# Kernel optimization log

Hardware: AMD Instinct MI355X
Metric: run time of the kernel (lower is better)

The kernel has to match this reference:

```python
"""Hybrid streaming-encoder trunk: 4 interleaved layers with sandwich RMSNorm.

Even layers use a short gated convolution mixer (LFM2 style). Odd layers use a chunked
gMLP spatial-gating mixer. Every layer also has a 4-head cross-attention into 256 memory
tokens. Each layer's single combined input projection is partitioned into
[mixer paths | memory-attention queries | SiLU gate]. The mixer output and the memory
read are concatenated, multiplied by SiLU(gate), passed through one output projection,
post-normed, and added to the residual.

Inputs:  x (BATCH, SEQ, D_MODEL), mem (BATCH, 256, D_MODEL), plus the parameters.
Output:  (BATCH, SEQ, D_MODEL)
"""
import jax, jax.numpy as jnp
from jax import lax

D_MODEL = 4096
BATCH = 1
SEQ = 16384
DEPTH = 4

N_MIXERS = 2
N_MEM = 256
MIX_WIDTH = D_MODEL
MEM_HEADS = 4
MEM_WIDTH = MIX_WIDTH // 4
MEM_HEAD_DIM = MEM_WIDTH // MEM_HEADS
BRANCH_WIDTH = MIX_WIDTH - MEM_WIDTH
CONV_WIDTH = 3
GMLP_BLOCK = 128
GMLP_GROUPS = 8
GMLP_GROUP_DIM = BRANCH_WIDTH // GMLP_GROUPS
CONV_IN_WIDTH = 3 * BRANCH_WIDTH + MEM_WIDTH + MIX_WIDTH
GMLP_IN_WIDTH = 2 * BRANCH_WIDTH + MEM_WIDTH + MIX_WIDTH
N_CONV_LAYERS = (DEPTH + 1) // 2
N_GMLP_LAYERS = DEPTH // 2
RMS_EPS = 1e-6
LN_EPS = 1e-5


def rms_norm(x, g):
    xf = x.astype(jnp.float32)
    y = xf * lax.rsqrt(jnp.mean(xf * xf, axis=-1, keepdims=True) + RMS_EPS)
    return (y * g.astype(jnp.float32)).astype(x.dtype)


def layer_norm(x, g, b):
    xf = x.astype(jnp.float32)
    mu = jnp.mean(xf, axis=-1, keepdims=True)
    xc = xf - mu
    y = xc * lax.rsqrt(jnp.mean(xc * xc, axis=-1, keepdims=True) + LN_EPS)
    return (y * g.astype(jnp.float32) + b.astype(jnp.float32)).astype(x.dtype)


def memory_attention(q, mem, mem_g, w_kv):
    b, s, _ = q.shape
    m = mem.shape[1]
    kv = rms_norm(mem, mem_g) @ w_kv
    k, v = jnp.split(kv, 2, axis=-1)
    q = q.reshape(b, s, MEM_HEADS, MEM_HEAD_DIM)
    k = k.reshape(b, m, MEM_HEADS, MEM_HEAD_DIM)
    v = v.reshape(b, m, MEM_HEADS, MEM_HEAD_DIM)
    scores = jnp.einsum('bshd,bmhd->bhsm', q, k).astype(jnp.float32) * (MEM_HEAD_DIM ** -0.5)
    p = jax.nn.softmax(scores, axis=-1).astype(v.dtype)
    o = jnp.einsum('bhsm,bmhd->bshd', p, v)
    return o.reshape(b, s, MEM_WIDTH)


def causal_short_conv(h, w):
    s = h.shape[1]
    hp = jnp.pad(h, ((0, 0), (CONV_WIDTH - 1, 0), (0, 0)))
    out = hp[:, 0:s] * w[0]
    for k in range(1, CONV_WIDTH):
        out = out + hp[:, k:k + s] * w[k]
    return out


def conv_branch(paths, w_conv):
    b_gate, c_gate, h = jnp.split(paths, 3, axis=-1)
    return b_gate * causal_short_conv(c_gate * h, w_conv)


def gmlp_branch(paths, ln_g, ln_b, w_s, b_s):
    z = jax.nn.gelu(paths)
    u, v = jnp.split(z, 2, axis=-1)
    v = layer_norm(v, ln_g, ln_b)
    b, s, _ = v.shape
    n_blocks = s // GMLP_BLOCK
    v = v.reshape(b, n_blocks, GMLP_BLOCK, GMLP_GROUPS, GMLP_GROUP_DIM)
    mask = jnp.tril(jnp.ones((GMLP_BLOCK, GMLP_BLOCK), dtype=bool))
    w = jnp.where(mask[None], w_s, jnp.zeros_like(w_s))
    f = jnp.einsum('gts,bnsgd->bntgd', w, v) + jnp.transpose(b_s)[None, None, :, :, None]
    return u * f.reshape(b, s, BRANCH_WIDTH)


def setup_inputs(seed: int = 0) -> dict:
    key = jax.random.key(seed)
    ks = jax.random.split(key, 16)
    f32 = jnp.float32
    x = jax.random.normal(ks[0], (BATCH, SEQ, D_MODEL), f32)
    mem = jax.random.normal(ks[1], (BATCH, N_MEM, D_MODEL), f32)
    pre_norm_g = 1.0 + 0.1 * jax.random.normal(ks[2], (DEPTH, D_MODEL), f32)
    post_norm_g = 1.0 + 0.1 * jax.random.normal(ks[3], (DEPTH, D_MODEL), f32)
    mem_norm_g = 1.0 + 0.1 * jax.random.normal(ks[4], (DEPTH, D_MODEL), f32)
    w_mem_kv = jax.random.normal(ks[5], (DEPTH, D_MODEL, 2 * MEM_WIDTH), f32) * D_MODEL ** -0.5
    w_out = jax.random.normal(ks[6], (DEPTH, MIX_WIDTH, D_MODEL), f32) * MIX_WIDTH ** -0.5
    conv_w_in = jax.random.normal(ks[7], (N_CONV_LAYERS, D_MODEL, CONV_IN_WIDTH), f32) * D_MODEL ** -0.5
    conv_w = jax.random.normal(ks[8], (N_CONV_LAYERS, CONV_WIDTH, BRANCH_WIDTH), f32) * CONV_WIDTH ** -0.5
    gmlp_w_in = jax.random.normal(ks[9], (N_GMLP_LAYERS, D_MODEL, GMLP_IN_WIDTH), f32) * D_MODEL ** -0.5
    gmlp_ln_g = 1.0 + 0.1 * jax.random.normal(ks[10], (N_GMLP_LAYERS, BRANCH_WIDTH), f32)
    gmlp_ln_b = 0.02 * jax.random.normal(ks[11], (N_GMLP_LAYERS, BRANCH_WIDTH), f32)
    gmlp_w_s = jax.random.normal(ks[12], (N_GMLP_LAYERS, GMLP_GROUPS, GMLP_BLOCK, GMLP_BLOCK), f32) * GMLP_BLOCK ** -0.5
    gmlp_b_s = 1.0 + 0.1 * jax.random.normal(ks[13], (N_GMLP_LAYERS, GMLP_GROUPS, GMLP_BLOCK), f32)
    return {"x": x, "mem": mem, "pre_norm_g": pre_norm_g, "post_norm_g": post_norm_g,
            "mem_norm_g": mem_norm_g, "w_mem_kv": w_mem_kv, "w_out": w_out,
            "conv_w_in": conv_w_in, "conv_w": conv_w, "gmlp_w_in": gmlp_w_in,
            "gmlp_ln_g": gmlp_ln_g, "gmlp_ln_b": gmlp_ln_b, "gmlp_w_s": gmlp_w_s,
            "gmlp_b_s": gmlp_b_s}


def reference(x, mem, pre_norm_g, post_norm_g, mem_norm_g, w_mem_kv, w_out,
              conv_w_in, conv_w, gmlp_w_in, gmlp_ln_g, gmlp_ln_b, gmlp_w_s, gmlp_b_s):
    for i in range(DEPTH):
        h = rms_norm(x, pre_norm_g[i])
        j = i // N_MIXERS
        if i % N_MIXERS == 0:
            proj = h @ conv_w_in[j]
            paths, q, z = jnp.split(proj, [3 * BRANCH_WIDTH, 3 * BRANCH_WIDTH + MEM_WIDTH], axis=-1)
            branch = conv_branch(paths, conv_w[j])
        else:
            proj = h @ gmlp_w_in[j]
            paths, q, z = jnp.split(proj, [2 * BRANCH_WIDTH, 2 * BRANCH_WIDTH + MEM_WIDTH], axis=-1)
            branch = gmlp_branch(paths, gmlp_ln_g[j], gmlp_ln_b[j], gmlp_w_s[j], gmlp_b_s[j])
        mem_out = memory_attention(q, mem, mem_norm_g[i], w_mem_kv[i])
        y = jnp.concatenate([branch, mem_out], axis=-1) * jax.nn.silu(z)
        y = y @ w_out[i]
        x = x + rms_norm(y, post_norm_g[i])
    return x
```

## Files before the change

kernel.hip:

```cpp
#include <hip/hip_runtime.h>
#include <cstdio>
#include <cstdint>
namespace pg8 {
#define PG8_LAS __attribute__((address_space(3)))
typedef unsigned short bf16_t;
typedef short bf16x8 __attribute__((ext_vector_type(8)));
typedef float f32x4 __attribute__((ext_vector_type(4)));
typedef unsigned u32x4 __attribute__((ext_vector_type(4)));
constexpr int BM = 256, BK = 64, HALF = 128, HTB = HALF * BK * 2  , STAGE_BYTES = 8 * HTB, NXCD = 8, WGM = 8;

__host__ __device__ __forceinline__ int lds_byte(int r, int c) { const int st = (r >> 4) * 2 + (c >> 5), rr = r & 15, cc = c & 31, ob = rr * 64 + cc * 2; return st * 1024 + (ob ^ (((ob >> 9) & 1) << 5)); }
__host__ __device__ __forceinline__ void stage_rc(int b, int& R, int& C) { const int st = b / 1024, sb = b % 1024, swz = sb ^ (((sb >> 9) & 1) << 5); R = (st >> 1) * 16 + swz / 64; C = (st & 1) * 32 + (swz % 64) / 2; }
__host__ __device__ __forceinline__ int perm32(int rho) { const int n = rho >> 4, i = rho & 15; return 8 * (i >> 2) + 4 * n + (i & 3); }

struct Unit { int pm, pn; };
struct Gemm { const bf16_t* A; const bf16_t* Bt; int M, N, K; };

struct StaticOrder {
    int nM, nN, nwg, G, c;
    __host__ __device__ void init(int M, int N, int G_, int c_) { nM = M / BM; nN = N / BM; nwg = nM * nN; G = G_; c = c_; }
    __host__ __device__ bool next(int i, Unit& u) const {
        const long L = (long)i * G + c; if (L >= nwg) return false;
        int wgid = (int)L; { const int q = nwg / NXCD, r = nwg % NXCD, xcd = wgid % NXCD, off = wgid / NXCD; wgid = (xcd < r ? xcd * (q + 1) : r * (q + 1) + (xcd - r) * q) + off; }
        const int nig = WGM * nN, gid = wgid / nig, fm = gid * WGM, gsz = (nM - fm) < WGM ? (nM - fm) : WGM;
// ... 433 lines not shown
    for (int j = 0; j < 4; ++j) { const int n = (lane >> 3) + 8 * j; const LAS float* s = scr + (8 * c) * 33 + (perm ? pg8::perm32(n) : n);
        v4u o; o.x = pk2(s[0 * 33] * g0[0], s[1 * 33] * g0[1]); o.y = pk2(s[2 * 33] * g0[2], s[3 * 33] * g0[3]); o.z = pk2(s[4 * 33] * g1[0], s[5 * 33] * g1[1]); o.w = pk2(s[6 * 33] * g1[2], s[7 * 33] * g1[3]);
        *(v4u*)(WT + (size_t)(slot0 + n) * DM + k0 + 8 * c) = o; }
    LDS_WAIT(); asm volatile("" ::: "memory");
}
__device__ __forceinline__ void row_to_bf16(const float* xr, float* rms_out  , bf16* nrow, int lane) {
    f32x4 v[16]; float ss = 0.f;
#pragma unroll
    for (int i = 0; i < 8; ++i) { const int col = 512 * i + 8 * lane; const f32x4 a = *(const f32x4*)(xr + col), b = *(const f32x4*)(xr + col + 4); v[2 * i] = a; v[2 * i + 1] = b;
        ss += (a[0] * a[0] + a[1] * a[1]) + (a[2] * a[2] + a[3] * a[3]) + (b[0] * b[0] + b[1] * b[1]) + (b[2] * b[2] + b[3] * b[3]); }
    ss = wave_sum(ss);
    const float rms = sqrtf(ss * (1.0f / DM) + RMS_EPS), rs = 1.0f / rms;
    if (rms_out && lane == 0) *rms_out = rms;
#pragma unroll
    for (int i = 0; i < 8; ++i) { const int col = 512 * i + 8 * lane; const f32x4 a = v[2 * i], b = v[2 * i + 1];
        v4u n; n.x = pk2(a[0] * rs, a[1] * rs); n.y = pk2(a[2] * rs, a[3] * rs); n.z = pk2(b[0] * rs, b[1] * rs); n.w = pk2(b[2] * rs, b[3] * rs); *(v4u*)(nrow + col) = n; }
}

struct Args { const float* in[14]; float* out; unsigned char* ws; int ph_lo, ph_hi; };

constexpr int I_KV = 64 * (NKV / 32), I_OUT = 64 * (DM / 32), I_CONV = 64 * (NIN_CONV / 32), I_GMLP = 64 * (NIN_GMLP / 32);
constexpr int NITEMS = 4 * I_KV + 4 * I_OUT + 2 * I_CONV + 2 * I_GMLP;
__device__ __forceinline__ void p0_item(const Args& a, unsigned char* ws, LAS float* scr, int it, int lane) {
    const float* pre_g = a.in[2]; const float* mem_g = a.in[4]; const float* w_kv = a.in[5]; const float* w_out = a.in[6]; const float* conv_w_in = a.in[7]; const float* gmlp_w_in = a.in[9];
    int r = it; const float* W; const float* gk; bf16* WT; int N, ng, type;
    if (r < 4 * I_KV) { const int l = r / I_KV; r -= l * I_KV; W = w_kv + (size_t)l * DM * NKV; N = NKV; ng = NKV / 32; type = 2; gk = mem_g + l * DM; WT = (bf16*)(ws + WS_WKV) + (size_t)l * NKV * DM; }
    else { r -= 4 * I_KV;
        if (r < 4 * I_OUT) { const int l = r / I_OUT; r -= l * I_OUT; W = w_out + (size_t)l * DM * DM; N = DM; ng = DM / 32; type = 2; gk = nullptr; WT = (bf16*)(ws + WS_WOUT) + (size_t)l * DM * DM; }
        else { r -= 4 * I_OUT;
            if (r < 2 * I_CONV) { const int j = r / I_CONV; r -= j * I_CONV; W = conv_w_in + (size_t)j * DM * NIN_CONV; N = NIN_CONV; ng = NIN_CONV / 32; type = 0; gk = pre_g + (2 * j) * DM; WT = (bf16*)(ws + WS_WIN + (j ? WIN_OFF2 : WIN_OFF0)); }
            else { r -= 2 * I_CONV; const int j = r / I_GMLP; r -= j * I_GMLP; W = gmlp_w_in + (size_t)j * DM * NIN_GMLP; N = NIN_GMLP; ng = NIN_GMLP / 32; type = 1; gk = pre_g + (2 * j + 1) * DM; WT = (bf16*)(ws + WS_WIN + (j ? WIN_OFF3 : WIN_OFF1)); } } }
    const int kb = r / ng, gi = r - kb * ng;
    int sa, sb; bool perm = true;
    if (type == 0) src_conv(gi, sa, sb, perm); else { sa = (type == 1) ? src32_gmlp(gi) : 32 * gi; sb = sa + 16; }
    cvt_item(W, N, sa, sb, perm, gk, WT, 32 * gi, 64 * kb, scr, lane);
}
__device__ __forceinline__ void p0a_convert(const Args& a, unsigned char* ws, LAS unsigned char* lds, int gw, int NGW, int wave, int lane) {
    LAS float* scr = (LAS float*)(lds + wave * 16384);
    for (int it = gw; it < 4 * I_KV; it += NGW) p0_item(a, ws, scr, it, lane);
    for (int m = gw; m < NMEM; m += NGW) row_to_bf16(a.in[1] + (size_t)m * DM, nullptr, (bf16*)(ws + WS_MEMB) + (size_t)m * DM, lane);
}
constexpr int CW_Q0 = 96;
__device__ __forceinline__ void p0b_convert(const Args& a, unsigned char* ws, LAS unsigned char* lds, int gw, int NGW, int wave, int lane) {
    LAS float* scr = (LAS float*)(lds + wave * 16384);
    unsigned* q = (unsigned*)(ws + WS_CTL) + CW_Q0;
    for (;;) { unsigned b = 0u; if (lane == 0) b = __hip_atomic_fetch_add(q, 16u, __ATOMIC_RELAXED, __HIP_MEMORY_SCOPE_AGENT);
        const int base = 4 * I_KV + (int)__builtin_amdgcn_readfirstlane(b); if (base >= NITEMS) break;
        for (int i = 0; i < 16; ++i) if (base + i < NITEMS) p0_item(a, ws, scr, base + i, lane); }
    for (int m = gw; m < SEQ; m += NGW) row_to_bf16(a.in[0] + (size_t)m * DM, (float*)(ws + WS_RSTD) + m, (bf16*)(ws + WS_HN) + (size_t)m * DM, lane);
}

constexpr int AT_LD = 264;
static_assert(256 * AT_LD * 2 <= MISC_OFF, "attention LDS map");
__device__ __forceinline__ void attn_stage(const bf16* src, size_t row_pitch, LAS unsigned char* lds, int tid_in) {
    int tid = tid_in; asm volatile("" : "+v"(tid));
    const bf16* g = src + (size_t)(tid >> 5) * row_pitch + 8 * (tid & 31);
    LAS unsigned char* l = lds + (tid >> 5) * (AT_LD * 2) + 16 * (tid & 31);
    v4u r[16];
#pragma unroll
    for (int it = 0; it < 16; ++it) r[it] = *(const v4u*)(g + (size_t)(16 * it) * row_pitch);
#pragma unroll
    for (int it = 0; it < 16; ++it) *(LAS v4u*)(l + it * (16 * AT_LD * 2)) = r[it];
}
__device__ __forceinline__ void attn_wg(const bf16* Q, const bf16* SZ, const bf16* Kl, const bf16* VTl, bf16* Y, int pb, int h, LAS unsigned char* lds, int tid) {
    const int lane = tid & 63, wave = __builtin_amdgcn_readfirstlane(tid >> 6), fr = lane & 15, fq = lane >> 4;
    const int t0 = 256 * pb + 32 * wave;
    attn_stage(Kl + HDIM * h, MEMW, lds, tid);
    const bf16* qp0 = Q + (size_t)(t0 + fr) * MEMW + HDIM * h + 8 * fq; const bf16* qp1 = qp0 + (size_t)16 * MEMW;
    bf16x8 qa = *(const bf16x8*)qp0, qb = *(const bf16x8*)qp1, qa1 = *(const bf16x8*)(qp0 + 32), qb1 = *(const bf16x8*)(qp1 + 32), qa2 = *(const bf16x8*)(qp0 + 64), qb2 = *(const bf16x8*)(qp1 + 64);
    __syncthreads();
    const LAS bf16* lrow = (const LAS bf16*)lds + (8 * (fr >> 2) + (fr & 3)) * AT_LD + 8 * fq;
    f32x4 s[2][16];
#pragma unroll
    for (int i = 0; i < 16; ++i) { s[0][i] = (f32x4){0.f, 0.f, 0.f, 0.f}; s[1][i] = s[0][i]; }
#pragma unroll 1
    for (int ks = 0; ks < 8; ++ks) {
        const int kn = (ks < 5) ? ks + 3 : 7; const bf16x8 qan = *(const bf16x8*)(qp0 + 32 * kn), qbn = *(const bf16x8*)(qp1 + 32 * kn);
#pragma unroll
        for (int g = 0; g < 8; ++g)
#pragma unroll
            for (int e = 0; e < 2; ++e) { const bf16x8 kf = *(const LAS bf16x8*)(lrow + (32 * g + 4 * e) * AT_LD + 32 * ks);
                s[0][2 * g + e] = __builtin_amdgcn_mfma_f32_16x16x32_bf16(kf, qa, s[0][2 * g + e], 0, 0, 0); s[1][2 * g + e] = __builtin_amdgcn_mfma_f32_16x16x32_bf16(kf, qb, s[1][2 * g + e], 0, 0, 0); }
        qa = qa1; qb = qb1; qa1 = qa2; qb1 = qb2; qa2 = qan; qb2 = qbn; }
    float inv[2]; bf16x8 pf[2][8];
#pragma unroll
    for (int tg = 0; tg < 2; ++tg) { float mx = s[tg][0][0];
#pragma unroll
        for (int i = 0; i < 16; ++i)
#pragma unroll
            for (int j = 0; j < 4; ++j) mx = fmaxf(mx, s[tg][i][j]);
        mx = fmaxf(mx, __shfl_xor(mx, 16)); mx = fmaxf(mx, __shfl_xor(mx, 32));
        float sum = 0.f; const float mxl = mx * 1.44269504f;
#pragma unroll
        for (int i = 0; i < 16; ++i)
#pragma unroll
            for (int j = 0; j < 4; ++j) { const float p = __builtin_amdgcn_exp2f(s[tg][i][j] * 1.44269504f - mxl); s[tg][i][j] = p; sum += p; }
        sum += __shfl_xor(sum, 16); sum += __shfl_xor(sum, 32); inv[tg] = 1.0f / sum;
#pragma unroll
        for (int g = 0; g < 8; ++g) { v4u w; w.x = pk2(s[tg][2 * g][0], s[tg][2 * g][1]); w.y = pk2(s[tg][2 * g][2], s[tg][2 * g][3]); w.z = pk2(s[tg][2 * g + 1][0], s[tg][2 * g + 1][1]); w.w = pk2(s[tg][2 * g + 1][2], s[tg][2 * g + 1][3]);
            pf[tg][g] = __builtin_bit_cast(bf16x8, w); } }
    __syncthreads();
    attn_stage(VTl + (size_t)HDIM * h * NMEM, NMEM, lds, tid);
    __syncthreads();
    const bf16* szp0 = SZ + (size_t)(t0 + fr) * MEMW + HDIM * h + 8 * fq; const bf16* szp1 = szp0 + (size_t)16 * MEMW;
    v4u z0 = *(const v4u*)szp0, z1 = *(const v4u*)szp1;
#pragma unroll 1
    for (int db2 = 0; db2 < 8; ++db2) { f32x4 o[2][2];
        const int dn = (db2 < 7) ? db2 + 1 : 7; const v4u z0n = *(const v4u*)(szp0 + 32 * dn), z1n = *(const v4u*)(szp1 + 32 * dn);
#pragma unroll
        for (int tg = 0; tg < 2; ++tg) { o[tg][0] = (f32x4){0.f, 0.f, 0.f, 0.f}; o[tg][1] = o[tg][0]; }
#pragma unroll
        for (int ks2 = 0; ks2 < 8; ++ks2)
#pragma unroll
            for (int e = 0; e < 2; ++e) { const bf16x8 vf = *(const LAS bf16x8*)(lrow + (32 * db2 + 4 * e) * AT_LD + 32 * ks2);
                o[0][e] = __builtin_amdgcn_mfma_f32_16x16x32_bf16(vf, pf[0][ks2], o[0][e], 0, 0, 0); o[1][e] = __builtin_amdgcn_mfma_f32_16x16x32_bf16(vf, pf[1][ks2], o[1][e], 0, 0, 0); }
#pragma unroll
        for (int tg = 0; tg < 2; ++tg) { const size_t t = (size_t)(t0 + 16 * tg + fr); const int col = HDIM * h + 32 * db2 + 8 * fq; const float iv = inv[tg];
            const v4u z = tg ? z1 : z0;
            v4u w; w.x = pk2(o[tg][0][0] * iv * bflo(z.x), o[tg][0][1] * iv * bfhi(z.x)); w.y = pk2(o[tg][0][2] * iv * bflo(z.y), o[tg][0][3] * iv * bfhi(z.y));
            w.z = pk2(o[tg][1][0] * iv * bflo(z.z), o[tg][1][1] * iv * bfhi(z.z)); w.w = pk2(o[tg][1][2] * iv * bflo(z.w), o[tg][1][3] * iv * bfhi(z.w));
            *(v4u*)(Y + t * DM + BRW + col) = w; }
        z0 = z0n; z1 = z1n; }
    __syncthreads();
}

constexpr int CONV_ROWS = 16;
__device__ __forceinline__ void conv_rows(const bf16* GZ, const bf16* CH, const float* cw  , bf16* Y, int t0, int cs, int lane) {
    const int c = 512 * cs + 8 * lane;
    const int th = (t0 >= 2) ? t0 - 2 : 0; const float hz = (t0 >= 2) ? 1.f : 0.f;
    v4u uc[CONV_ROWS + 2], ug[CONV_ROWS];
    uc[0] = *(const v4u*)(CH + (size_t)th * BRW + c); uc[1] = *(const v4u*)(CH + (size_t)(th + 1) * BRW + c);
#pragma unroll
    for (int r = 0; r < CONV_ROWS; ++r) { uc[r + 2] = *(const v4u*)(CH + (size_t)(t0 + r) * BRW + c); ug[r] = *(const v4u*)(GZ + (size_t)(t0 + r) * BRW + c); }
    float w0[8], w1[8], w2[8], p2[8], p1[8];
    { const f32x4 a = *(const f32x4*)(cw + c), b = *(const f32x4*)(cw + c + 4), d = *(const f32x4*)(cw + BRW + c), e = *(const f32x4*)(cw + BRW + c + 4), f = *(const f32x4*)(cw + 2 * BRW + c), g = *(const f32x4*)(cw + 2 * BRW + c + 4);
#pragma unroll
      for (int i = 0; i < 4; ++i) { w0[i] = a[i]; w0[4 + i] = b[i]; w1[i] = d[i]; w1[4 + i] = e[i]; w2[i] = f[i]; w2[4 + i] = g[i]; } }
    p2[0] = bflo(uc[0].x) * hz; p2[1] = bfhi(uc[0].x) * hz; p2[2] = bflo(uc[0].y) * hz; p2[3] = bfhi(uc[0].y) * hz; p2[4] = bflo(uc[0].z) * hz; p2[5] = bfhi(uc[0].z) * hz; p2[6] = bflo(uc[0].w) * hz; p2[7] = bfhi(uc[0].w) * hz;
    p1[0] = bflo(uc[1].x) * hz; p1[1] = bfhi(uc[1].x) * hz; p1[2] = bflo(uc[1].y) * hz; p1[3] = bfhi(uc[1].y) * hz; p1[4] = bflo(uc[1].z) * hz; p1[5] = bfhi(uc[1].z) * hz; p1[6] = bflo(uc[1].w) * hz; p1[7] = bfhi(uc[1].w) * hz;
#pragma unroll
    for (int r = 0; r < CONV_ROWS; ++r) { const v4u u = uc[r + 2], q = ug[r];
        float cu[8], gz[8], o[8];
        cu[0] = bflo(u.x); cu[1] = bfhi(u.x); cu[2] = bflo(u.y); cu[3] = bfhi(u.y); cu[4] = bflo(u.z); cu[5] = bfhi(u.z); cu[6] = bflo(u.w); cu[7] = bfhi(u.w);
        gz[0] = bflo(q.x); gz[1] = bfhi(q.x); gz[2] = bflo(q.y); gz[3] = bfhi(q.y); gz[4] = bflo(q.z); gz[5] = bfhi(q.z); gz[6] = bflo(q.w); gz[7] = bfhi(q.w);
#pragma unroll
        for (int i = 0; i < 8; ++i) { o[i] = gz[i] * (w0[i] * p2[i] + w1[i] * p1[i] + w2[i] * cu[i]); p2[i] = p1[i]; p1[i] = cu[i]; }
        v4u w; w.x = pk2(o[0], o[1]); w.y = pk2(o[2], o[3]); w.z = pk2(o[4], o[5]); w.w = pk2(o[6], o[7]);
        *(v4u*)(Y + (size_t)(t0 + r) * DM + c) = w; }
}

constexpr int SP_LD = 136;
constexpr int SP_WL = 0, SP_VTL = 128 * SP_LD * 2, SP_MU = SP_VTL + 384 * SP_LD * 2, SP_RS = SP_MU + 512, SP_END = SP_RS + 512;
static_assert(SP_END <= MISC_OFF, "spatial LDS map");
__device__ __forceinline__ void spatial_unit(const bf16* VG, const bf16* UZ, const float* vst, const float* Wg, const float* bsg, const float* lng, const float* lnb, bf16* Y, int nb, int g, LAS unsigned char* lds, int tid) {
    LAS bf16* WL = (LAS bf16*)(lds + SP_WL); LAS bf16* VTL = (LAS bf16*)(lds + SP_VTL); LAS float* MU = (LAS float*)(lds + SP_MU); LAS float* RS = (LAS float*)(lds + SP_RS);
    const int lane = tid & 63, wave = __builtin_amdgcn_readfirstlane(tid >> 6), fr = lane & 15, fq = lane >> 4;
    { const int row = tid >> 2, part = tid & 3; const float* q = vst + (size_t)(128 * nb + row) * 96 + 24 * part; float s1 = 0.f, s2 = 0.f;
        f32x4 pq[6];
#pragma unroll
        for (int k = 0; k < 6; ++k) pq[k] = *(const f32x4*)(q + 4 * k);
#pragma unroll
        for (int k = 0; k < 6; ++k) { s1 += pq[k][0] + pq[k][2]; s2 += pq[k][1] + pq[k][3]; }
        s1 += __shfl_xor(s1, 1); s1 += __shfl_xor(s1, 2); s2 += __shfl_xor(s2, 1); s2 += __shfl_xor(s2, 2);
        if (part == 0) { const float mu = s1 * (1.0f / BRW), var = s2 * (1.0f / BRW) - mu * mu; MU[row] = mu; RS[row] = 1.0f / sqrtf(var + LNORM_EPS); } }
    { const int t = tid >> 2, s0 = (tid & 3) * 32;
#pragma unroll
        for (int q = 0; q < 4; ++q) { const int sb = s0 + 8 * q; const f32x4 a = *(const f32x4*)(Wg + t * 128 + sb), b = *(const f32x4*)(Wg + t * 128 + sb + 4);
            float v[8] = {a[0], a[1], a[2], a[3], b[0], b[1], b[2], b[3]};
#pragma unroll
            for (int e = 0; e < 8; ++e) v[e] = (sb + e <= t) ? v[e] : 0.f;
            v4u o; o.x = pk2(v[0], v[1]); o.y = pk2(v[2], v[3]); o.z = pk2(v[4], v[5]); o.w = pk2(v[6], v[7]);
            *(LAS v4u*)(WL + t * SP_LD + sb) = o; } }
    __syncthreads();
    { const int s = (lane & 31) + 32 * (wave & 3); const float mu = MU[s], rs = RS[s];
#pragma unroll
        for (int it = 0; it < 12; ++it) { const int c = 8 * ((lane >> 5) + 2 * (wave >> 2) + 4 * it);
            const v4u u = *(const v4u*)(VG + (size_t)(128 * nb + s) * BRW + 384 * g + c);
            const f32x4 g0 = *(const f32x4*)(lng + 384 * g + c), g1 = *(const f32x4*)(lng + 384 * g + c + 4), b0 = *(const f32x4*)(lnb + 384 * g + c), b1 = *(const f32x4*)(lnb + 384 * g + c + 4);
            float v[8] = {bflo(u.x), bfhi(u.x), bflo(u.y), bfhi(u.y), bflo(u.z), bfhi(u.z), bflo(u.w), bfhi(u.w)};
#pragma unroll
            for (int e = 0; e < 8; ++e) { const float gg = e < 4 ? g0[e & 3] : g1[e & 3], bb = e < 4 ? b0[e & 3] : b1[e & 3]; VTL[(c + e) * SP_LD + s] = (bf16)f2bf((v[e] - mu) * rs * gg + bb); } } }
    __syncthreads();
    const int th = wave >> 2, d0w = 96 * (wave & 3);
    f32x4 acc[4][3][2];
#pragma unroll
    for (int i = 0; i < 4; ++i)
#pragma unroll
        for (int dp = 0; dp < 3; ++dp) { acc[i][dp][0] = (f32x4){0.f, 0.f, 0.f, 0.f}; acc[i][dp][1] = (f32x4){0.f, 0.f, 0.f, 0.f}; }
#pragma unroll
    for (int i = 0; i < 4; ++i) { const int tb = th ? ((i == 0) ? 1 : (i == 1) ? 2 : (i == 2) ? 5 : 6) : ((i == 0) ? 0 : (i == 1) ? 3 : (i == 2) ? 4 : 7); const int kmax = tb >> 1;
#pragma unroll
        for (int ks = 0; ks < 4; ++ks) if (ks <= kmax) {
            const bf16x8 bw = *(const LAS bf16x8*)(WL + (16 * tb + fr) * SP_LD + 32 * ks + 8 * fq);
#pragma unroll
            for (int dp = 0; dp < 3; ++dp)
#pragma unroll
                for (int e = 0; e < 2; ++e) { const bf16x8 av = *(const LAS bf16x8*)(VTL + (d0w + 32 * dp + 8 * (fr >> 2) + 4 * e + (fr & 3)) * SP_LD + 32 * ks + 8 * fq);
                    acc[i][dp][e] = __builtin_amdgcn_mfma_f32_16x16x32_bf16(av, bw, acc[i][dp][e], 0, 0, 0); } } }
#pragma unroll
    for (int i = 0; i < 4; ++i) { const int tb = th ? ((i == 0) ? 1 : (i == 1) ? 2 : (i == 2) ? 5 : 6) : ((i == 0) ? 0 : (i == 1) ? 3 : (i == 2) ? 4 : 7);
        const int tl = 16 * tb + fr; const float bs = bsg[tl]; const size_t row = (size_t)(128 * nb + tl);
#pragma unroll
        for (int dp = 0; dp < 3; ++dp) { const int d = 384 * g + d0w + 32 * dp + 8 * fq; const v4u u = *(const v4u*)(UZ + row * BRW + d);
            const f32x4 f0 = acc[i][dp][0] + bs, f1 = acc[i][dp][1] + bs;
            v4u w; w.x = pk2(bflo(u.x) * f0[0], bfhi(u.x) * f0[1]); w.y = pk2(bflo(u.y) * f0[2], bfhi(u.y) * f0[3]); w.z = pk2(bflo(u.z) * f1[0], bfhi(u.z) * f1[1]); w.w = pk2(bflo(u.w) * f1[2], bfhi(u.w) * f1[3]);
            *(v4u*)(Y + row * DM + d) = w; } }
    __syncthreads();
}

__device__ __forceinline__ void p4_rows(const bf16* YO, const float* yss, const float* gpost, bf16* HN, float* rmsv, bf16* HNw, float* rmsw, float* out, bool last, int m0, int nrows, int lane) {
    for (int m = m0; m < m0 + nrows; ++m) {
        const float tot = wave_sum(yss[(size_t)m * 64 + lane]); const float rsy = 1.0f / sqrtf(tot * (1.0f / DM) + RMS_EPS); const float rmo = rmsv[m];
        float ss = 0.f; float xn[8][8];
#pragma unroll
        for (int i = 0; i < 8; ++i) { const int col = 512 * i + 8 * lane;
            const v4u yo = *(const v4u*)(YO + (size_t)m * DM + col), hb = *(const v4u*)(HN + (size_t)m * DM + col); const f32x4 g0 = *(const f32x4*)(gpost + col) * rsy, g1 = *(const f32x4*)(gpost + col + 4) * rsy;
            xn[i][0] = bflo(hb.x) * rmo + bflo(yo.x) * g0[0]; xn[i][1] = bfhi(hb.x) * rmo + bfhi(yo.x) * g0[1]; xn[i][2] = bflo(hb.y) * rmo + bflo(yo.y) * g0[2]; xn[i][3] = bfhi(hb.y) * rmo + bfhi(yo.y) * g0[3];
            xn[i][4] = bflo(hb.z) * rmo + bflo(yo.z) * g1[0]; xn[i][5] = bfhi(hb.z) * rmo + bfhi(yo.z) * g1[1]; xn[i][6] = bflo(hb.w) * rmo + bflo(yo.w) * g1[2]; xn[i][7] = bfhi(hb.w) * rmo + bfhi(yo.w) * g1[3];
#pragma unroll
            for (int e = 0; e < 8; ++e) ss += xn[i][e] * xn[i][e];
            if (last) { *(f32x4*)(out + (size_t)m * DM + col) = (f32x4){xn[i][0], xn[i][1], xn[i][2], xn[i][3]}; *(f32x4*)(out + (size_t)m * DM + col + 4) = (f32x4){xn[i][4], xn[i][5], xn[i][6], xn[i][7]}; } }
        if (!last) { ss = wave_sum(ss); const float rmn = sqrtf(ss * (1.0f / DM) + RMS_EPS), rs = 1.0f / rmn;
            if (lane == 0) rmsw[m] = rmn;
#pragma unroll
            for (int i = 0; i < 8; ++i) { const int col = 512 * i + 8 * lane;
                v4u w; w.x = pk2(xn[i][0] * rs, xn[i][1] * rs); w.y = pk2(xn[i][2] * rs, xn[i][3] * rs); w.z = pk2(xn[i][4] * rs, xn[i][5] * rs); w.w = pk2(xn[i][6] * rs, xn[i][7] * rs); *(v4u*)(HNw + (size_t)m * DM + col) = w; } }
    }
}

constexpr int CW_TEAM = 8192;
constexpr int CW_TMO = 64;
__device__ __forceinline__ void team_barrier(unsigned* ctl, int tm, unsigned gen, int nbr) {
    asm volatile("s_waitcnt vmcnt(0)" ::: "memory");
    __syncthreads();
    if (threadIdx.x == 0) {
        __builtin_amdgcn_fence(__ATOMIC_RELEASE, "agent");
        asm volatile("s_waitcnt vmcnt(0)" ::: "memory");
        unsigned* mine = ctl + CW_TEAM + 64 * tm; unsigned* other = ctl + CW_TEAM + 64 * (nbr >= 0 ? nbr : tm);
        (void)xb_add(mine, 1u);
        const unsigned want = 4u * gen; unsigned sp = 0u;
        while (xb_ld(mine) < want || xb_ld(other) < want) { __builtin_amdgcn_s_sleep(1);
            if ((++sp & 255u) == 0u) { if (xb_ld(ctl + CW_TMO)) break; if (sp > XB_SPIN_CAP) { atomicAdd(ctl + CW_TMO, 1u); break; } } }
        __builtin_amdgcn_fence(__ATOMIC_ACQUIRE, "agent");
        asm volatile("s_waitcnt vmcnt(0)" ::: "memory");
    }
    __syncthreads();
}

__global__ void __launch_bounds__(NWAVES * 64, 2) mk_fwd(Args args) {
    extern __shared__ __attribute__((aligned(16))) unsigned char lds_raw[];
    LAS unsigned char* lds = (LAS unsigned char*)lds_raw;
    const int G = gridDim.x, NGW = G * NWAVES;
    unsigned char* ws = args.ws;
    const int lo = args.ph_lo, hi = args.ph_hi;
    if (threadIdx.x < 32) ((LAS unsigned*)(lds + MISC_OFF))[threadIdx.x] = 0u;
    __syncthreads();
    XcdBarrier bar; bar.bar = (unsigned*)(ws + WS_CTL) + CW_BAR; bar.x = 0; bar.st = (volatile LAS unsigned*)(lds + MISC_OFF);
    if (hi - lo > 1) bar = xcd_barrier_post((unsigned*)(ws + WS_CTL) + CW_BAR, (volatile LAS unsigned*)(lds + MISC_OFF));
#define IN(k) (lo <= (k) && (k) < hi)
#define OPAQUE_IDS() int tid_ = threadIdx.x; asm volatile("" : "+v"(tid_)); const int tid = tid_, lane = tid & 63, wave = __builtin_amdgcn_readfirstlane(tid >> 6); int bx_ = blockIdx.x; asm volatile("" : "+s"(bx_)); const int gw = bx_ * NWAVES + wave; (void)gw; (void)lane
#define SEAM(k) do { if (IN(k) && IN((k) + 1)) for (int rb_ = 0; rb_ < REP_BAR; ++rb_) xcd_barrier(bar); } while (0)

    bf16* const A1 = (bf16*)(ws + WS_A1); bf16* const A2 = (bf16*)(ws + WS_A2); bf16* const QB = (bf16*)(ws + WS_Q); bf16* const SZ = (bf16*)(ws + WS_SZ);
    bf16* const YB = (bf16*)(ws + WS_Y); bf16* const YO = (bf16*)(ws + WS_YO); bf16* const KVB = (bf16*)(ws + WS_KV);
    float* const VST = (float*)(ws + WS_VST); float* const YSS = (float*)(ws + WS_YSS); bf16* const HN = (bf16*)(ws + WS_HN);

    if (TLB_WARM) {
        const unsigned idx = (blockIdx.x >> 3) * (NWAVES * 64) + threadIdx.x, nthr = (G >> 3) * (NWAVES * 64); unsigned acc = 0u;
        const size_t szs[8] = {(size_t)SEQ * DM * 4, (size_t)DEPTH * DM * NKV * 4, (size_t)DEPTH * DM * DM * 4, (size_t)2 * DM * NIN_CONV * 4, (size_t)2 * DM * NIN_GMLP * 4, (size_t)WS_END, (size_t)SEQ * DM * 4, (size_t)NMEM * DM * 4};
        const unsigned char* ptrs[8] = {(const unsigned char*)args.in[0], (const unsigned char*)args.in[5], (const unsigned char*)args.in[6], (const unsigned char*)args.in[7], (const unsigned char*)args.in[9], (const unsigned char*)ws, (const unsigned char*)args.out, (const unsigned char*)args.in[1]};
#pragma unroll
        for (int r = 0; r < 8; ++r) for (size_t pg = idx; pg < (szs[r] >> 16); pg += nthr) acc += *(const volatile unsigned*)(ptrs[r] + (pg << 16));
        asm volatile("" :: "v"(acc));
    }
    for (int ra = 0; ra < REP_ALL; ++ra) {
    if (ra) xcd_barrier(bar);
    if (IN(0)) { for (int rep = 0; rep < REP_P0; ++rep) { OPAQUE_IDS(); p0a_convert(args, ws, lds, gw, NGW, wave, lane); } }
    SEAM(0);
    if (IN(1)) {
        for (int rep = 0; rep < REP_KV; ++rep) {
        pg8::Gemm g{(const bf16*)(ws + WS_MEMB), (const bf16*)(ws + WS_WKV), NMEM, DEPTH * NKV, DM}; pg8::StaticOrder S; S.init(NMEM, DEPTH * NKV, G, (int)blockIdx.x);
        pg8::EpiKV E{KVB};
        pg8::gemm_phase<pg8::EpiKV, pg8::StaticOrder, GP_ALIGN, GP_SP2>(lds, g, S, E); }
        { OPAQUE_IDS(); p0b_convert(args, ws, lds, gw, NGW, wave, lane); }
    }
    SEAM(1);
    unsigned* const ctl = (unsigned*)(ws + WS_CTL);
    for (int L = 0; L < DEPTH; ++L) {
        const int k0 = 2 + 4 * L, gm = L & 1, jj = L >> 1;
        if (IN(k0)) for (int rep = 0; rep < REP_P1; ++rep) {
            const size_t woff = (L == 0) ? WIN_OFF0 : (L == 1) ? WIN_OFF1 : (L == 2) ? WIN_OFF2 : WIN_OFF3; const int nin = gm ? NIN_GMLP : NIN_CONV;
            pg8::Gemm g{HN, (const bf16*)(ws + WS_WIN + woff), SEQ, nin, DM}; pg8::StaticOrder S; S.init(SEQ, nin, G, (int)blockIdx.x);
            pg8::EpiProj E{A1, VST, gm, YB, args.in[8] + (size_t)jj * 3 * BRW, (float*)(ws + WS_CHT) + (size_t)jj * 256 * 2 * BRW, (float*)(ws + WS_GZH) + (size_t)jj * 256 * 2 * BRW};
            pg8::gemm_phase<pg8::EpiProj, pg8::StaticOrder, GP_ALIGN, GP_SP2>(lds, g, S, E);
            if (REP_SYNC && rep + 1 < REP_P1) xcd_barrier(bar);
        }
        { OPAQUE_IDS(); const int tm = 8 * (bx_ & 7) + ((bx_ >> 3) & 7); team_barrier(ctl, tm, 15 * ra + 4 * L + 1, (gm == 0 && tm > 0) ? tm - 1 : -1); }
        if (IN(k0 + 1)) for (int rep = 0; rep < (gm ? REP_P2G : REP_P2); ++rep) { OPAQUE_IDS(); const int tm = 8 * (bx_ & 7) + ((bx_ >> 3) & 7), km = bx_ >> 6;
            const bf16* Kl = KVB + (size_t)L * (2 * 256 * 1024); const bf16* VTl = Kl + 256 * 1024;
            if (gm) {
                const float* ws_w = args.in[12] + (size_t)jj * 8 * 128 * 128; const float* bs = args.in[13] + (size_t)jj * 8 * 128; const float* lng = args.in[10] + (size_t)jj * BRW; const float* lnb = args.in[11] + (size_t)jj * BRW;
                for (int i = 0; i < 4; ++i) { const int un = 4 * km + i, nb = 2 * tm + (un >> 3), gg = un & 7;
                    spatial_unit(A2, A1, VST, ws_w + (size_t)gg * 128 * 128, bs + gg * 128, lng, lnb, YB, nb, gg, lds, tid); }
            } else {
                const float* cw = args.in[8] + (size_t)jj * 3 * BRW; const int gr = 4 * tm + km;
                if (gr > 0) { const float* cht = (const float*)(ws + WS_CHT) + ((size_t)jj * 256 + (gr - 1)) * 2 * BRW; const float* gzh = (const float*)(ws + WS_GZH) + ((size_t)jj * 256 + gr) * 2 * BRW;
                    for (int c = 4 * tid; c < BRW; c += 4 * NWAVES * 64) {
                        const f32x4 w0 = *(const f32x4*)(cw + c), w1 = *(const f32x4*)(cw + BRW + c), a0 = *(const f32x4*)(cht + c), a1 = *(const f32x4*)(cht + BRW + c), g0 = *(const f32x4*)(gzh + c), g1 = *(const f32x4*)(gzh + BRW + c);
                        bf16* y0 = YB + (size_t)(64 * gr) * DM + c; bf16* y1 = y0 + DM; const v2u u0 = *(const v2u*)y0, u1 = *(const v2u*)y1;
                        const f32x4 f0 = g0 * (w0 * a0 + w1 * a1), f1 = g1 * (w0 * a1);
                        v2u o0, o1; o0.x = pk2(bflo(u0.x) + f0[0], bfhi(u0.x) + f0[1]); o0.y = pk2(bflo(u0.y) + f0[2], bfhi(u0.y) + f0[3]); o1.x = pk2(bflo(u1.x) + f1[0], bfhi(u1.x) + f1[1]); o1.y = pk2(bflo(u1.y) + f1[2], bfhi(u1.y) + f1[3]);
                        *(v2u*)y0 = o0; *(v2u*)y1 = o1; } }
            }
            for (int ra2 = 0; ra2 < REP_ATT; ++ra2) attn_wg(QB, SZ, Kl, VTl, YB, tm, km, lds, tid);
        }
        { OPAQUE_IDS(); const int tm = 8 * (bx_ & 7) + ((bx_ >> 3) & 7); team_barrier(ctl, tm, 15 * ra + 4 * L + 2, -1); }
        if (IN(k0 + 2)) for (int rep = 0; rep < REP_P3; ++rep) {
            pg8::Gemm g{YB, (const bf16*)(ws + WS_WOUT) + (size_t)L * DM * DM, SEQ, DM, DM}; pg8::StaticOrder S; S.init(SEQ, DM, G, (int)blockIdx.x);
            pg8::EpiOut E{YO, YSS};
            if (FAKE_P3) { pg8::FakeOrder SF; SF.init(SEQ, DM, G, (int)blockIdx.x); pg8::gemm_phase<pg8::EpiOut, pg8::FakeOrder, GP_ALIGN, GP_SP2>(lds, g, SF, E); }
            pg8::gemm_phase<pg8::EpiOut, pg8::StaticOrder, GP_ALIGN, GP_SP2>(lds, g, S, E);
            if (REP_SYNC && rep + 1 < REP_P3) xcd_barrier(bar);
        }
        { OPAQUE_IDS(); const int tm = 8 * (bx_ & 7) + ((bx_ >> 3) & 7); team_barrier(ctl, tm, 15 * ra + 4 * L + 3, -1); }
        if (IN(k0 + 3)) { OPAQUE_IDS(); const int tm = 8 * (bx_ & 7) + ((bx_ >> 3) & 7), km = bx_ >> 6;
            for (int rep = 1; rep < REP_P4; ++rep) p4_rows(YO, YSS, args.in[3] + (size_t)L * DM, HN, (float*)(ws + WS_RSTD), YB, (float*)(ws + WS_RSTDM), args.out, L == DEPTH - 1, 256 * tm + 64 * km + 8 * wave, 8, lane);
            p4_rows(YO, YSS, args.in[3] + (size_t)L * DM, HN, (float*)(ws + WS_RSTD), HN, (float*)(ws + WS_RSTD), args.out, L == DEPTH - 1, 256 * tm + 64 * km + 8 * wave, 8, lane); }
        if (L < DEPTH - 1) { OPAQUE_IDS(); const int tm = 8 * (bx_ & 7) + ((bx_ >> 3) & 7); team_barrier(ctl, tm, 15 * ra + 4 * L + 4, -1); if (GRID_PER_LAYER) xcd_barrier(bar); }
    }
    }
#undef IN
#undef SEAM
}

extern "C" void kernel_launch(void* const* d_in, const int* in_sizes, int n_in, void* d_out, int out_size, void* d_ws, size_t ws_size, hipStream_t stream) {
    static int grid = 0;
    if (grid == 0) {
        if (n_in != 14 || in_sizes[0] != SEQ * DM || out_size != SEQ * DM || ws_size < WS_END) { fprintf(stderr, "kernel_launch: unexpected shapes / workspace (n_in %d, in0 %d, out %d, ws %zu, need %zu); nothing launched\n", n_in, n_in > 0 ? in_sizes[0] : -1, out_size, ws_size, (size_t)WS_END); grid = -1; return; }
        int dev = 0, cus = 0, per_cu = 0;
        if (hipGetDevice(&dev) != hipSuccess || hipDeviceGetAttribute(&cus, hipDeviceAttributeMultiprocessorCount, dev) != hipSuccess) { grid = -1; return; }
        if (hipFuncSetAttribute((const void*)mk_fwd, hipFuncAttributeMaxDynamicSharedMemorySize, LDS_BYTES) != hipSuccess) { fprintf(stderr, "kernel_launch: hipFuncSetAttribute failed\n"); grid = -1; return; }
        if (hipOccupancyMaxActiveBlocksPerMultiprocessor(&per_cu, (const void*)mk_fwd, NWAVES * 64, LDS_BYTES) != hipSuccess || per_cu < 1) { fprintf(stderr, "kernel_launch: occupancy query says %d\n", per_cu); }
        (void)hipGetLastError();
        grid = cus;
    }
    if (grid < 0) return;
    if (hipMemsetAsync((char*)d_ws + WS_CTL, 0, CTL_ZERO_BYTES, stream) != hipSuccess) return;
    Args a{};
    for (int i = 0; i < 14; ++i) a.in[i] = (const float*)d_in[i];
    a.out = (float*)d_out; a.ws = (unsigned char*)d_ws;
#if MK_ONE_LAUNCH
    a.ph_lo = 0; a.ph_hi = NPHASE;
    hipLaunchKernelGGL(mk_fwd, dim3(grid), dim3(NWAVES * 64), LDS_BYTES, stream, a);
#else
    for (int k = 0; k < NPHASE; ++k) { a.ph_lo = k; a.ph_hi = k + 1; hipLaunchKernelGGL(mk_fwd, dim3(grid), dim3(NWAVES * 64), LDS_BYTES, stream, a); }
#endif
}
```

Before: 8.369 ms.

## Fuse four gMLP spatial units per workgroup with prefetched V loads and UZ

Replaces four separate spatial_unit calls with one spatial_member routine. The LayerNorm statistics are computed once per 128-row block, and the next group's V rows are prefetched into registers while the current group is processed. The gate UZ values are loaded before the MFMA loop, and the MFMA work is split into two halves so the accumulator arrays stay small. This aims to hide global-load latency and remove redundant barriers and stats passes, at the cost of more live registers (12 v4u prefetch buffers).

```diff
diff --git a/kernel.hip b/kernel.hip
--- a/kernel.hip
+++ b/kernel.hip
@@ -609,9 +609,14 @@
 constexpr int SP_LD = 136;
 constexpr int SP_WL = 0, SP_VTL = 128 * SP_LD * 2, SP_MU = SP_VTL + 384 * SP_LD * 2, SP_RS = SP_MU + 512, SP_END = SP_RS + 512;
 static_assert(SP_END <= MISC_OFF, "spatial LDS map");
-__device__ __forceinline__ void spatial_unit(const bf16* VG, const bf16* UZ, const float* vst, const float* Wg, const float* bsg, const float* lng, const float* lnb, bf16* Y, int nb, int g, LAS unsigned char* lds, int tid) {
+__device__ __forceinline__ void spatial_member(const bf16* VG, const bf16* UZ, const float* vst, const float* Wl  , const float* bsl  , const float* lng, const float* lnb, bf16* Y, int nb, int g0, LAS unsigned char* lds, int tid) {
     LAS bf16* WL = (LAS bf16*)(lds + SP_WL); LAS bf16* VTL = (LAS bf16*)(lds + SP_VTL); LAS float* MU = (LAS float*)(lds + SP_MU); LAS float* RS = (LAS float*)(lds + SP_RS);
     const int lane = tid & 63, wave = __builtin_amdgcn_readfirstlane(tid >> 6), fr = lane & 15, fq = lane >> 4;
+    const int sv = (lane & 31) + 32 * (wave & 3), cv0 = 8 * ((lane >> 5) + 2 * (wave >> 2));
+    const bf16* vrow = VG + (size_t)(128 * nb + sv) * BRW + cv0;
+    v4u vr[12];
+#pragma unroll
+    for (int it = 0; it < 12; ++it) vr[it] = *(const v4u*)(vrow + 384 * g0 + 32 * it);
     { const int row = tid >> 2, part = tid & 3; const float* q = vst + (size_t)(128 * nb + row) * 96 + 24 * part; float s1 = 0.f, s2 = 0.f;
         f32x4 pq[6];
 #pragma unroll
@@ -620,49 +625,56 @@
         for (int k = 0; k < 6; ++k) { s1 += pq[k][0] + pq[k][2]; s2 += pq[k][1] + pq[k][3]; }
         s1 += __shfl_xor(s1, 1); s1 += __shfl_xor(s1, 2); s2 += __shfl_xor(s2, 1); s2 += __shfl_xor(s2, 2);
         if (part == 0) { const float mu = s1 * (1.0f / BRW), var = s2 * (1.0f / BRW) - mu * mu; MU[row] = mu; RS[row] = 1.0f / sqrtf(var + LNORM_EPS); } }
-    { const int t = tid >> 2, s0 = (tid & 3) * 32;
-#pragma unroll
-        for (int q = 0; q < 4; ++q) { const int sb = s0 + 8 * q; const f32x4 a = *(const f32x4*)(Wg + t * 128 + sb), b = *(const f32x4*)(Wg + t * 128 + sb + 4);
-            float v[8] = {a[0], a[1], a[2], a[3], b[0], b[1], b[2], b[3]};
-#pragma unroll
-            for (int e = 0; e < 8; ++e) v[e] = (sb + e <= t) ? v[e] : 0.f;
+    __syncthreads();
+    const float mu = MU[sv], rs = RS[sv];
+    const int th = wave >> 2, d0w = 96 * (wave & 3);
+#pragma unroll
+    for (int iu = 0; iu < 4; ++iu) { const int g = g0 + iu; const float* Wg = Wl + (size_t)g * 128 * 128; const float* bsg = bsl + g * 128;
+        f32x4 wa[4], wb[4]; const int tw = tid >> 2, s0 = (tid & 3) * 32;
+#pragma unroll
+        for (int q = 0; q < 4; ++q) { wa[q] = *(const f32x4*)(Wg + tw * 128 + s0 + 8 * q); wb[q] = *(const f32x4*)(Wg + tw * 128 + s0 + 8 * q + 4); }
+#pragma unroll
+        for (int it = 0; it < 12; ++it) { const int c = cv0 + 32 * it; const v4u u = vr[it];
+            const f32x4 ga = *(const f32x4*)(lng + 384 * g + c), gb = *(const f32x4*)(lng + 384 * g + c + 4), ba = *(const f32x4*)(lnb + 384 * g + c), bb = *(const f32x4*)(lnb + 384 * g + c + 4);
+            float v[8] = {bflo(u.x), bfhi(u.x), bflo(u.y), bfhi(u.y), bflo(u.z), bfhi(u.z), bflo(u.w), bfhi(u.w)};
+#pragma unroll
+            for (int e = 0; e < 8; ++e) { const float gg = e < 4 ? ga[e & 3] : gb[e & 3], bq = e < 4 ? ba[e & 3] : bb[e & 3]; VTL[(c + e) * SP_LD + sv] = (bf16)f2bf((v[e] - mu) * rs * gg + bq); } }
+#pragma unroll
+        for (int q = 0; q < 4; ++q) { const int sb = s0 + 8 * q; float v[8] = {wa[q][0], wa[q][1], wa[q][2], wa[q][3], wb[q][0], wb[q][1], wb[q][2], wb[q][3]};
+#pragma unroll
+            for (int e = 0; e < 8; ++e) v[e] = (sb + e <= tw) ? v[e] : 0.f;
             v4u o; o.x = pk2(v[0], v[1]); o.y = pk2(v[2], v[3]); o.z = pk2(v[4], v[5]); o.w = pk2(v[6], v[7]);
-            *(LAS v4u*)(WL + t * SP_LD + sb) = o; } }
-    __syncthreads();
-    { const int s = (lane & 31) + 32 * (wave & 3); const float mu = MU[s], rs = RS[s];
-#pragma unroll
-        for (int it = 0; it < 12; ++it) { const int c = 8 * ((lane >> 5) + 2 * (wave >> 2) + 4 * it);
-            const v4u u = *(const v4u*)(VG + (size_t)(128 * nb + s) * BRW + 384 * g + c);
-            const f32x4 g0 = *(const f32x4*)(lng + 384 * g + c), g1 = *(const f32x4*)(lng + 384 * g + c + 4), b0 = *(const f32x4*)(lnb + 384 * g + c), b1 = *(const f32x4*)(lnb + 384 * g + c + 4);
-            float v[8] = {bflo(u.x), bfhi(u.x), bflo(u.y), bfhi(u.y), bflo(u.z), bfhi(u.z), bflo(u.w), bfhi(u.w)};
-#pragma unroll
-            for (int e = 0; e < 8; ++e) { const float gg = e < 4 ? g0[e & 3] : g1[e & 3], bb = e < 4 ? b0[e & 3] : b1[e & 3]; VTL[(c + e) * SP_LD + s] = (bf16)f2bf((v[e] - mu) * rs * gg + bb); } } }
-    __syncthreads();
-    const int th = wave >> 2, d0w = 96 * (wave & 3);
-    f32x4 acc[4][3][2];
-#pragma unroll
-    for (int i = 0; i < 4; ++i)
-#pragma unroll
-        for (int dp = 0; dp < 3; ++dp) { acc[i][dp][0] = (f32x4){0.f, 0.f, 0.f, 0.f}; acc[i][dp][1] = (f32x4){0.f, 0.f, 0.f, 0.f}; }
-#pragma unroll
-    for (int i = 0; i < 4; ++i) { const int tb = th ? ((i == 0) ? 1 : (i == 1) ? 2 : (i == 2) ? 5 : 6) : ((i == 0) ? 0 : (i == 1) ? 3 : (i == 2) ? 4 : 7); const int kmax = tb >> 1;
-#pragma unroll
-        for (int ks = 0; ks < 4; ++ks) if (ks <= kmax) {
-            const bf16x8 bw = *(const LAS bf16x8*)(WL + (16 * tb + fr) * SP_LD + 32 * ks + 8 * fq);
-#pragma unroll
-            for (int dp = 0; dp < 3; ++dp)
-#pragma unroll
-                for (int e = 0; e < 2; ++e) { const bf16x8 av = *(const LAS bf16x8*)(VTL + (d0w + 32 * dp + 8 * (fr >> 2) + 4 * e + (fr & 3)) * SP_LD + 32 * ks + 8 * fq);
-                    acc[i][dp][e] = __builtin_amdgcn_mfma_f32_16x16x32_bf16(av, bw, acc[i][dp][e], 0, 0, 0); } } }
-#pragma unroll
-    for (int i = 0; i < 4; ++i) { const int tb = th ? ((i == 0) ? 1 : (i == 1) ? 2 : (i == 2) ? 5 : 6) : ((i == 0) ? 0 : (i == 1) ? 3 : (i == 2) ? 4 : 7);
-        const int tl = 16 * tb + fr; const float bs = bsg[tl]; const size_t row = (size_t)(128 * nb + tl);
-#pragma unroll
-        for (int dp = 0; dp < 3; ++dp) { const int d = 384 * g + d0w + 32 * dp + 8 * fq; const v4u u = *(const v4u*)(UZ + row * BRW + d);
-            const f32x4 f0 = acc[i][dp][0] + bs, f1 = acc[i][dp][1] + bs;
-            v4u w; w.x = pk2(bflo(u.x) * f0[0], bfhi(u.x) * f0[1]); w.y = pk2(bflo(u.y) * f0[2], bfhi(u.y) * f0[3]); w.z = pk2(bflo(u.z) * f1[0], bfhi(u.z) * f1[1]); w.w = pk2(bflo(u.w) * f1[2], bfhi(u.w) * f1[3]);
-            *(v4u*)(Y + row * DM + d) = w; } }
-    __syncthreads();
+            *(LAS v4u*)(WL + tw * SP_LD + sb) = o; }
+        if (iu < 3) {
+#pragma unroll
+            for (int it = 0; it < 12; ++it) vr[it] = *(const v4u*)(vrow + 384 * (g + 1) + 32 * it); }
+        __syncthreads();
+#pragma unroll
+        for (int hf = 0; hf < 2; ++hf) {
+            v4u uz[2][3]; f32x4 acc[2][3][2];
+#pragma unroll
+            for (int i2 = 0; i2 < 2; ++i2) { const int i = 2 * hf + i2; const int tb = th ? ((i == 0) ? 1 : (i == 1) ? 2 : (i == 2) ? 5 : 6) : ((i == 0) ? 0 : (i == 1) ? 3 : (i == 2) ? 4 : 7);
+#pragma unroll
+                for (int dp = 0; dp < 3; ++dp) { uz[i2][dp] = *(const v4u*)(UZ + (size_t)(128 * nb + 16 * tb + fr) * BRW + 384 * g + d0w + 32 * dp + 8 * fq); acc[i2][dp][0] = (f32x4){0.f, 0.f, 0.f, 0.f}; acc[i2][dp][1] = (f32x4){0.f, 0.f, 0.f, 0.f}; } }
+#pragma unroll
+            for (int i2 = 0; i2 < 2; ++i2) { const int i = 2 * hf + i2; const int tb = th ? ((i == 0) ? 1 : (i == 1) ? 2 : (i == 2) ? 5 : 6) : ((i == 0) ? 0 : (i == 1) ? 3 : (i == 2) ? 4 : 7); const int kmax = tb >> 1;
+#pragma unroll
+                for (int ks = 0; ks < 4; ++ks) if (ks <= kmax) {
+                    const bf16x8 bw = *(const LAS bf16x8*)(WL + (16 * tb + fr) * SP_LD + 32 * ks + 8 * fq);
+#pragma unroll
+                    for (int dp = 0; dp < 3; ++dp)
+#pragma unroll
+                        for (int e = 0; e < 2; ++e) { const bf16x8 av = *(const LAS bf16x8*)(VTL + (d0w + 32 * dp + 8 * (fr >> 2) + 4 * e + (fr & 3)) * SP_LD + 32 * ks + 8 * fq);
+                            acc[i2][dp][e] = __builtin_amdgcn_mfma_f32_16x16x32_bf16(av, bw, acc[i2][dp][e], 0, 0, 0); } } }
+#pragma unroll
+            for (int i2 = 0; i2 < 2; ++i2) { const int i = 2 * hf + i2; const int tb = th ? ((i == 0) ? 1 : (i == 1) ? 2 : (i == 2) ? 5 : 6) : ((i == 0) ? 0 : (i == 1) ? 3 : (i == 2) ? 4 : 7);
+                const int tl = 16 * tb + fr; const float bs = bsg[tl]; const size_t row = (size_t)(128 * nb + tl);
+#pragma unroll
+                for (int dp = 0; dp < 3; ++dp) { const int d = 384 * g + d0w + 32 * dp + 8 * fq; const v4u u = uz[i2][dp];
+                    const f32x4 f0 = acc[i2][dp][0] + bs, f1 = acc[i2][dp][1] + bs;
+                    v4u w; w.x = pk2(bflo(u.x) * f0[0], bfhi(u.x) * f0[1]); w.y = pk2(bflo(u.y) * f0[2], bfhi(u.y) * f0[3]); w.z = pk2(bflo(u.z) * f1[0], bfhi(u.z) * f1[1]); w.w = pk2(bflo(u.w) * f1[2], bfhi(u.w) * f1[3]);
+                    *(v4u*)(Y + row * DM + d) = w; } } }
+        __syncthreads(); }
 }
 
 __device__ __forceinline__ void p4_rows(const bf16* YO, const float* yss, const float* gpost, bf16* HN, float* rmsv, bf16* HNw, float* rmsw, float* out, bool last, int m0, int nrows, int lane) {
@@ -757,8 +769,7 @@
             const bf16* Kl = KVB + (size_t)L * (2 * 256 * 1024); const bf16* VTl = Kl + 256 * 1024;
             if (gm) {
                 const float* ws_w = args.in[12] + (size_t)jj * 8 * 128 * 128; const float* bs = args.in[13] + (size_t)jj * 8 * 128; const float* lng = args.in[10] + (size_t)jj * BRW; const float* lnb = args.in[11] + (size_t)jj * BRW;
-                for (int i = 0; i < 4; ++i) { const int un = 4 * km + i, nb = 2 * tm + (un >> 3), gg = un & 7;
-                    spatial_unit(A2, A1, VST, ws_w + (size_t)gg * 128 * 128, bs + gg * 128, lng, lnb, YB, nb, gg, lds, tid); }
+                spatial_member(A2, A1, VST, ws_w, bs, lng, lnb, YB, 2 * tm + (km >> 1), 4 * (km & 1), lds, tid);
             } else {
                 const float* cw = args.in[8] + (size_t)jj * 3 * BRW; const int gr = 4 * tm + km;
                 if (gr > 0) { const float* cht = (const float*)(ws + WS_CHT) + ((size_t)jj * 256 + (gr - 1)) * 2 * BRW; const float* gzh = (const float*)(ws + WS_GZH) + ((size_t)jj * 256 + gr) * 2 * BRW;
```

After: 8.275 ms. Within noise of the previous version (-1.1%).
